# Performance work log

Measured on AMD Instinct MI355X. Metric: run time of the kernel, lower is better.

Reference implementation:

```python
import math, functools
import jax, jax.numpy as jnp
from jax import lax
import numpy as np

D_MODEL = 2048
BATCH = 2
SEQ = 4096
DEPTH = 4
DEC_BATCH = 8
DEC_SEQ = 4
PAST_LEN = 16384

D_FF = 5504
EPS = 1e-6
N_BRANCH = 4
CONV_WIDTH = 3
W_CONV = 512
ATTN_GROUPS = ((128, 1), (512, 4), (2048, 16))
HEADS_PER_GROUP = 4
ATTN_HEAD_DIM = 64
N_ATTN_HEADS = HEADS_PER_GROUP * len(ATTN_GROUPS)
W_ATTN = N_ATTN_HEADS * ATTN_HEAD_DIM
ATTN_OUT = HEADS_PER_GROUP * ATTN_HEAD_DIM
GLA_HEADS = 4
GLA_DK = 64
GLA_DV = 128
GLA_LOW_RANK = 16
GLA_TAU = 16.0
GLA_CHUNK = 64
POOL_WINDOWS = (2, 4, 8, 16)
POOL_GROUP = 128
W_POOL = POOL_GROUP * len(POOL_WINDOWS)
POOL_HIST = max(POOL_WINDOWS) - 1
IN_SIZES = (W_CONV, W_CONV, W_CONV, W_ATTN, W_ATTN, W_ATTN,
            GLA_HEADS * GLA_DK, GLA_HEADS * GLA_DK, GLA_HEADS * GLA_DV, GLA_HEADS * GLA_DV,
            GLA_LOW_RANK, W_POOL, N_BRANCH * D_MODEL)
N_IN = sum(IN_SIZES)


def rmsnorm(x, g):
    xf = x.astype(jnp.float32)
    xf = xf * lax.rsqrt(jnp.mean(xf * xf, axis=-1, keepdims=True) + EPS)
    return xf.astype(x.dtype) * g


def swiglu(x, w_gate, w_up, w_down):
    return (jax.nn.silu(x @ w_gate) * (x @ w_up)) @ w_down


def alibi_slopes():
    i = jnp.arange(1, N_ATTN_HEADS + 1, dtype=jnp.float32)
    return jnp.exp2(-8.0 * i / N_ATTN_HEADS)


def short_conv(u, buf, w):
    T = u.shape[1]
    ext = jnp.concatenate([buf.astype(u.dtype), u], axis=1)
    z = ext[:, 0:T] * w[0]
    for i in range(1, CONV_WIDTH):
        z = z + ext[:, i:i + T] * w[i]
    return z, ext[:, T:]


def pool_mix(u, buf, pos0, w_grp, scale):
    B, T, _ = u.shape
    G = len(POOL_WINDOWS)
    ext = jnp.concatenate([buf.astype(u.dtype), u], axis=1)
    cs = jnp.cumsum(ext.astype(jnp.float32), axis=1)
    cs = jnp.pad(cs, ((0, 0), (1, 0), (0, 0))).reshape(B, POOL_HIST + T + 1, G, POOL_GROUP)
    pos = (pos0 + jnp.arange(T)).astype(jnp.float32)
    hi = cs[:, POOL_HIST + 1:]
    means = []
    for g, w in enumerate(POOL_WINDOWS):
        lo = cs[:, POOL_HIST + 1 - w: POOL_HIST + 1 - w + T, g]
        cnt = jnp.minimum(float(w), pos + 1.0)
        means.append((hi[:, :, g] - lo) / cnt[None, :, None])
    d = jnp.stack(means, axis=2) - u.reshape(B, T, G, POOL_GROUP).astype(jnp.float32)
    y = jnp.einsum('btgc,gcd->btgd', d.astype(u.dtype), w_grp).reshape(B, T, W_POOL) * scale
    return y, ext[:, T:]


def dilated_attn_prompt(q, k, v, slopes, window, dil):
    B, S, H, E = q.shape
    nk = window // dil
    M = S // dil
    nb = -(-M // nk)
    Mp = nb * nk

    def sub(a):
        a = a.reshape(B, M, dil, H, E).transpose(0, 2, 1, 3, 4)
        a = jnp.pad(a, ((0, 0), (0, 0), (0, Mp - M), (0, 0), (0, 0)))
        return a.reshape(B, dil, nb, nk, H, E)

    def with_prev(a):
        prev = jnp.pad(a, ((0, 0), (0, 0), (1, 0), (0, 0), (0, 0), (0, 0)))[:, :, :-1]
        return jnp.concatenate([prev, a], axis=3)

    qb = sub(q)
    kb = with_prev(sub(k))
    vb = with_prev(sub(v))
    s = jnp.einsum('brnqhe,brnkhe->brnhqk', qb, kb).astype(jnp.float32) / math.sqrt(E)
    qi = jnp.arange(nk)[:, None]
    ki = jnp.arange(2 * nk)[None, :]
    dist = qi - ki + nk
    key_sub = jnp.arange(nb)[:, None, None] * nk + ki[None] - nk
    valid = (dist >= 0) & (dist <= nk) & (key_sub >= 0)
    s = s - slopes[:, None, None] * (dist * dil).astype(jnp.float32)
    s = jnp.where(valid[:, None], s, -jnp.inf)
    m = jnp.max(s, axis=-1, keepdims=True)
    p = jnp.exp(s - m)
    l = jnp.sum(p, axis=-1, keepdims=True)
    o = jnp.einsum('brnhqk,brnkhe->brnhqe', p, vb.astype(jnp.float32)) / l
    lse = (m + jnp.log(l))[..., 0]

    def unsub(a):
        a = jnp.moveaxis(a, 3, 4)
        a = a.reshape((B, dil, Mp) + a.shape[4:])[:, :, :M]
        return jnp.moveaxis(a, 1, 2).reshape((B, S) + a.shape[3:])

    return unsub(o), unsub(lse)


def dilated_attn_sample(q, k_all, v_all, slopes, window, dil):
    B, T, H, E = q.shape
    L = k_all.shape[1] - T
    nk = window // dil
    steps = jnp.arange(nk + 1)
    idx = L + jnp.arange(T)[:, None] - steps[None, :] * dil
    valid = idx >= 0
    idx = jnp.maximum(idx, 0)
    kk = k_all[:, idx]
    vv = v_all[:, idx]
    s = jnp.einsum('bthe,btkhe->bthk', q, kk).astype(jnp.float32) / math.sqrt(E)
    s = s - slopes[:, None] * (steps * dil).astype(jnp.float32)[None, :]
    s = jnp.where(valid[:, None, :], s, -jnp.inf)
    m = jnp.max(s, axis=-1, keepdims=True)
    p = jnp.exp(s - m)
    l = jnp.sum(p, axis=-1, keepdims=True)
    o = jnp.einsum('bthk,btkhe->bthe', p, vv.astype(jnp.float32)) / l
    lse = (m + jnp.log(l))[..., 0]
    return o, lse


def merge_groups(outs, lses):
    w = jax.nn.softmax(jnp.stack(lses, 0), axis=0)
    o = jnp.sum(w[..., None] * jnp.stack(outs, 0), axis=0)
    return o.reshape(o.shape[:2] + (-1,))


def attend_prompt(q, k, v, slopes):
    outs, lses, bufs = [], [], []
    for g, (window, dil) in enumerate(ATTN_GROUPS):
        hs = slice(g * HEADS_PER_GROUP, (g + 1) * HEADS_PER_GROUP)
        o, lse = dilated_attn_prompt(q[:, :, hs], k[:, :, hs], v[:, :, hs], slopes[hs], window, dil)
        outs.append(o)
        lses.append(lse)
        n_keep = min(window, q.shape[1])
        bufs.append(jnp.stack([k[:, -n_keep:, hs], v[:, -n_keep:, hs]], axis=2))
    return merge_groups(outs, lses).astype(q.dtype), bufs


def attend_sample(q, k, v, slopes, caches):
    outs, lses, bufs = [], [], []
    for g, (window, dil) in enumerate(ATTN_GROUPS):
        hs = slice(g * HEADS_PER_GROUP, (g + 1) * HEADS_PER_GROUP)
        buf = caches[g]
        L = buf.shape[1]
        k_all = jnp.concatenate([buf[:, :, 0].astype(k.dtype), k[:, :, hs]], axis=1)
        v_all = jnp.concatenate([buf[:, :, 1].astype(v.dtype), v[:, :, hs]], axis=1)
        o, lse = dilated_attn_sample(q[:, :, hs], k_all, v_all, slopes[hs], window, dil)
        outs.append(o)
        lses.append(lse)
        bufs.append(jnp.stack([k_all[:, -L:], v_all[:, -L:]], axis=2))
    return merge_groups(outs, lses).astype(q.dtype), bufs


def gla_chunked(q, k, v, log_a, S0):
    B, T, H, K = q.shape
    V = v.shape[-1]
    C = min(GLA_CHUNK, T)
    n = -(-T // C)
    Tp = n * C

    def blocks(a):
        a = jnp.pad(a.astype(jnp.float32), ((0, 0), (0, Tp - T), (0, 0), (0, 0)))
        return a.reshape(B, n, C, H, a.shape[-1]).transpose(1, 0, 3, 2, 4)

    qf, kf, vf = blocks(q), blocks(k), blocks(v)
    b = jnp.cumsum(blocks(log_a), axis=3)
    b_last = b[:, :, :, -1:]
    q_t = qf * jnp.exp(b)
    k_t = kf * jnp.exp(-b)
    k_end = kf * jnp.exp(b_last - b)
    mask = jnp.tril(jnp.ones((C, C), dtype=bool))
    A = jnp.where(mask, jnp.einsum('nbhtk,nbhsk->nbhts', q_t, k_t), 0.0)
    o_intra = jnp.einsum('nbhts,nbhsv->nbhtv', A, vf)
    dS = jnp.einsum('nbhsk,nbhsv->nbhkv', k_end, vf)
    decay = jnp.exp(b_last[:, :, :, 0])

    def step(S, inp):
        dec, d = inp
        return dec[..., None] * S + d, S

    S_fin, S_prev = lax.scan(step, S0.astype(jnp.float32), (decay, dS))
    o = o_intra + jnp.einsum('nbhtk,nbhkv->nbhtv', q_t, S_prev)
    o = o.transpose(1, 0, 3, 2, 4).reshape(B, Tp, H, V)[:, :T]
    return o.astype(q.dtype), S_fin.astype(S0.dtype)


def token_mix(xn, p, conv_buf, pool_buf, gla_state, pos0, attend):
    B, T, _ = xn.shape
    split_at = np.cumsum(IN_SIZES)[:-1].tolist()
    (c_b, c_c, c_h, a_q, a_k, a_v, g_q, g_k, g_v, g_r, g_lr, pool_in, gate_in) = jnp.split(
        xn @ p['w_in'], split_at, axis=-1)
    z, conv_new = short_conv(c_c * c_h, conv_buf, p['conv_w'])
    y_a = c_b * z
    hd = (B, T, N_ATTN_HEADS, ATTN_HEAD_DIM)
    q = rmsnorm(a_q.reshape(hd), p['q_gain'])
    k = rmsnorm(a_k.reshape(hd), p['k_gain'])
    y_b, win_new = attend(q, k, a_v.reshape(hd))
    gq = g_q.reshape(B, T, GLA_HEADS, GLA_DK) * (GLA_DK ** -0.5)
    gk = g_k.reshape(B, T, GLA_HEADS, GLA_DK)
    gv = g_v.reshape(B, T, GLA_HEADS, GLA_DV)
    log_a = jax.nn.log_sigmoid((g_lr @ p['gla_w_a2'] + p['gla_b_a']).astype(jnp.float32)) / GLA_TAU
    o, gla_new = gla_chunked(gq, gk, gv, log_a.reshape(B, T, GLA_HEADS, GLA_DK), gla_state)
    y_c = rmsnorm(o, p['gla_norm']).reshape(B, T, GLA_HEADS * GLA_DV) * jax.nn.silu(g_r)
    y_d, pool_new = pool_mix(pool_in, pool_buf, pos0, p['pool_w'], p['pool_scale'])
    gates = jax.nn.sigmoid(gate_in.reshape(B, T, N_BRANCH, D_MODEL))
    merged = (gates[:, :, 0] * (y_a @ p['up_a']) + gates[:, :, 1] * (y_b @ p['up_b'])
              + gates[:, :, 2] * (y_c @ p['up_c']) + gates[:, :, 3] * (y_d @ p['up_d']))
    return merged @ p['w_out'], (conv_new, win_new, gla_new, pool_new)


def decoder_layer(x, p, conv_buf, pool_buf, gla_state, pos0, attend):
    x = x + 0.5 * swiglu(rmsnorm(x, p['n_ff1']), p['ff1_gate'], p['ff1_up'], p['ff1_down'])
    mix, new_state = token_mix(rmsnorm(x, p['n_mix']), p, conv_buf, pool_buf, gla_state, pos0, attend)
    x = x + mix
    x = x + 0.5 * swiglu(rmsnorm(x, p['n_ff2']), p['ff2_gate'], p['ff2_up'], p['ff2_down'])
    return x, new_state


def setup_inputs(seed: int = 0) -> dict:
    key = jax.random.key(seed)
    keys = iter(jax.random.split(key, 40))

    def nrm(shape, scale=1.0):
        return jax.random.normal(next(keys), shape, jnp.float32) * scale

    def gain(shape):
        return 1.0 + 0.02 * jax.random.normal(next(keys), shape, jnp.float32)

    d = {}
    d['x_prompt'] = nrm((BATCH, SEQ, D_MODEL))
    d['x_sample'] = nrm((DEC_BATCH, DEC_SEQ, D_MODEL))
    d['state_conv'] = nrm((DEPTH, DEC_BATCH, CONV_WIDTH - 1, W_CONV))
    for window, _ in ATTN_GROUPS:
        d['cache_w%d_kv' % window] = nrm((DEPTH, DEC_BATCH, min(window, PAST_LEN), 2, HEADS_PER_GROUP, ATTN_HEAD_DIM))
    d['state_gla'] = nrm((DEPTH, DEC_BATCH, GLA_HEADS, GLA_DK, GLA_DV))
# ... rest of the reference not shown
```

## Files before the change

### kernel.hip

```cpp
#include <hip/hip_runtime.h>
#include <cstdio>
#include <cstdint>
#include <cstring>
#ifndef PROBE_DUP
#define PROBE_DUP 0
#endif
namespace pg8 {
#define PG8_LAS __attribute__((address_space(3)))
typedef unsigned short bf16_t;
typedef short bf16x8 __attribute__((ext_vector_type(8)));
typedef float f32x4 __attribute__((ext_vector_type(4)));
typedef unsigned u32x4 __attribute__((ext_vector_type(4)));
constexpr int BM = 256, BK = 64, HALF = 128, HTB = HALF * BK * 2  , STAGE_BYTES = 8 * HTB, NXCD = 8, WGM = 8;

__host__ __device__ __forceinline__ int lds_byte(int r, int c) { const int st = (r >> 4) * 2 + (c >> 5), rr = r & 15, cc = c & 31, ob = rr * 64 + cc * 2; return st * 1024 + (ob ^ (((ob >> 9) & 1) << 5)); }
__host__ __device__ __forceinline__ void stage_rc(int b, int& R, int& C) { const int st = b / 1024, sb = b % 1024, swz = sb ^ (((sb >> 9) & 1) << 5); R = (st >> 1) * 16 + swz / 64; C = (st & 1) * 32 + (swz % 64) / 2; }
__host__ __device__ __forceinline__ int perm32(int rho) { const int n = rho >> 4, i = rho & 15; return 8 * (i >> 2) + 4 * n + (i & 3); }

struct Unit { int pm, pn, ri; };
struct Gemm { const bf16_t* A; const bf16_t* Bt; int M, N, K; };

struct StaticOrder {
    int nM, nN, nwg, G, c, rep;
    __host__ __device__ void init(int M, int N, int G_, int c_, int rep_ = 1) { nM = M / BM; nN = N / BM; nwg = nM * nN; G = G_; c = c_; rep = rep_; }
// ... 6 lines not shown
        { const int q = nwg / NXCD, r = nwg % NXCD, xcd = wgid % NXCD, off = wgid / NXCD; wgid = (xcd < r ? xcd * (q + 1) : r * (q + 1) + (xcd - r) * q) + off; }
        const int nig = WGM * nN, gid = wgid / nig, fm = gid * WGM, gsz = (nM - fm) < WGM ? (nM - fm) : WGM;
        u.pm = fm + ((wgid % nig) % gsz); u.pn = (wgid % nig) / gsz; u.ri = (int)(L / nwg); return true;
    }
    __device__ __forceinline__ void a_ready(const Unit&) const {}
    __device__ __forceinline__ void done(const Unit&) const {}
};

template <class Epi, class Sched, bool ALIGN_EPI = false, bool SP2 = false>
__device__ __forceinline__ void gemm_phase(PG8_LAS unsigned char* lds, const Gemm g, const Sched S, const Epi E, const int tid) {
    const int wid = __builtin_amdgcn_readfirstlane(tid >> 6), lane = tid & 63, wr = wid >> 2, wc = wid & 3, fr = lane & 15, fq = lane >> 4;
    const int K = g.K, nt = K / BK;
    unsigned voffA[2], voffB[2];
#pragma unroll
    for (int i = 0; i < 2; ++i) { int R, C; stage_rc(tid * 16 + i * 8192, R, C); const int Rb = Epi::PERM ? ((R & ~31) + perm32(R & 31)) : R;
        voffA[i] = (unsigned)(R * K + C) * 2u; voffB[i] = (unsigned)(Rb * K + C) * 2u; }
    const size_t kstep = (size_t)(BK * 2);
    const size_t hstep = (size_t)HALF * K * 2;
    const size_t tstep = 2 * hstep;
    const unsigned ldsw = (unsigned)wid * 1024u;
    const int aoff = lds_byte(wr * 64 + fr, fq * 8), boff = lds_byte(wc * 32 + fr, fq * 8);
#define PG8_SA(b, h) (((b) * 2 + (h)) * HTB)
#define PG8_SB(b, h) ((4 + (b) * 2 + (h)) * HTB)
#define PG8_STAGE(bufoff, gbase, voff) do { _Pragma("unroll") for (int _i = 0; _i < 2; ++_i) \
        __builtin_amdgcn_global_load_lds((const unsigned*)((const char*)(gbase) + (voff)[_i]), (PG8_LAS unsigned*)(lds + (bufoff) + ldsw + _i * 8192), 16, 0, 0); } while (0)
#define PG8_LDA(dst, b, h) do { _Pragma("unroll") for (int m = 0; m < 4; ++m) _Pragma("unroll") for (int k = 0; k < 2; ++k) dst[m][k] = *(const PG8_LAS bf16x8*)(lds + PG8_SA(b, h) + aoff + m * 2048 + k * 1024); } while (0)
#define PG8_LDB(dst, b, h) do { _Pragma("unroll") for (int n = 0; n < 2; ++n) _Pragma("unroll") for (int k = 0; k < 2; ++k) dst[n][k] = *(const PG8_LAS bf16x8*)(lds + PG8_SB(b, h) + boff + n * 2048 + k * 1024); } while (0)
#define PG8_MMA(ai, bj, At, Bt) do { __builtin_amdgcn_s_setprio(1); _Pragma("unroll") for (int m = 0; m < 4; ++m) _Pragma("unroll") for (int n = 0; n < 2; ++n) _Pragma("unroll") for (int k = 0; k < 2; ++k) \
        acc[ai][bj][m][n] = __builtin_amdgcn_mfma_f32_16x16x32_bf16(Bt[n][k], At[m][k], acc[ai][bj][m][n], 0, 0, 0); __builtin_amdgcn_s_setprio(0); } while (0)
#define PG8_WAIT_V(n) asm volatile("s_waitcnt vmcnt(" #n ")" ::: "memory")
#define PG8_WAIT_L(n) asm volatile("s_waitcnt lgkmcnt(" #n ")" ::: "memory")
#define PG8_BAR __builtin_amdgcn_s_barrier()
#define PG8_SCHED __builtin_amdgcn_sched_barrier(0)
    Unit cur, nxt; int ui = 0;
    if (!S.next(0, cur)) return;
    f32x4 acc[2][2][4][2];
#pragma unroll
    for (int a = 0; a < 2; ++a)
#pragma unroll
        for (int b = 0; b < 2; ++b)
#pragma unroll
            for (int m = 0; m < 4; ++m)
#pragma unroll
                for (int n = 0; n < 2; ++n) acc[a][b][m][n] = (f32x4){0.f, 0.f, 0.f, 0.f};
    bf16x8 At[4][2], B0[2][2], B1[2][2];
    const char* cA = (const char*)g.A + (size_t)cur.pm * tstep; const char* cB = (const char*)g.Bt + (size_t)cur.pn * tstep;
    S.a_ready(cur);
    if constexpr (SP2) {
        PG8_STAGE(PG8_SB(0, 0), cB, voffB); PG8_STAGE(PG8_SB(0, 1), cB + hstep, voffB); PG8_STAGE(PG8_SA(0, 0), cA, voffA); PG8_STAGE(PG8_SA(0, 1), cA + hstep, voffA);
        if (wr == 1) PG8_BAR;
        PG8_WAIT_V(2); PG8_BAR;
        PG8_STAGE(PG8_SB(1, 0), cB + kstep, voffB); PG8_STAGE(PG8_SA(1, 0), cA + kstep, voffA); PG8_STAGE(PG8_SB(1, 1), cB + hstep + kstep, voffB);
        PG8_WAIT_V(6); PG8_BAR;
    } else {
        PG8_STAGE(PG8_SB(0, 0), cB, voffB); PG8_STAGE(PG8_SA(0, 0), cA, voffA); PG8_STAGE(PG8_SB(0, 1), cB + hstep, voffB); PG8_STAGE(PG8_SA(0, 1), cA + hstep, voffA);
        if (wr == 1) PG8_BAR;
        PG8_WAIT_V(4); PG8_BAR;
        PG8_STAGE(PG8_SB(1, 0), cB + kstep, voffB); PG8_STAGE(PG8_SA(1, 0), cA + kstep, voffA); PG8_STAGE(PG8_SB(1, 1), cB + hstep + kstep, voffB);
        PG8_WAIT_V(6); PG8_BAR;
    }
    for (;;) {
        const bool has_next = S.next(ui + 1, nxt);
        const char* nA = has_next ? (const char*)g.A + (size_t)nxt.pm * tstep : cA; const char* nB = has_next ? (const char*)g.Bt + (size_t)nxt.pn * tstep : cB;
        for (int t = 0; t < nt; t += 2) {
            const bool last = (t == nt - 2);
            const char* a1 = cA + (size_t)(t + 1) * kstep;
            const char* a2 = last ? nA : cA + (size_t)(t + 2) * kstep; const char* b2 = last ? nB : cB + (size_t)(t + 2) * kstep;
            const char* a3 = a2 + kstep; const char* b3 = b2 + kstep;
            if (last && has_next) S.a_ready(nxt);
            if constexpr (Epi::HAS_MID) { if (t == 8 || t == 12 || t == 20) E.mid(acc, cur, t, wr, wc, fr, fq); }
            if constexpr (SP2) {
            PG8_LDB(B0, 0, 0); PG8_LDB(B1, 0, 1); PG8_SCHED; PG8_LDA(At, 0, 0); PG8_STAGE(PG8_SA(1, 1), a1 + hstep, voffA);
            PG8_WAIT_V(8); PG8_WAIT_L(0); PG8_BAR; PG8_MMA(0, 0, At, B0); PG8_MMA(0, 1, At, B1); PG8_BAR; PG8_SCHED;
            PG8_LDA(At, 0, 1); PG8_STAGE(PG8_SB(0, 0), b2, voffB); PG8_STAGE(PG8_SB(0, 1), b2 + hstep, voffB); PG8_STAGE(PG8_SA(0, 0), a2, voffA);
            PG8_WAIT_V(8); PG8_WAIT_L(0); PG8_BAR; PG8_MMA(1, 0, At, B0); PG8_MMA(1, 1, At, B1); PG8_BAR; PG8_SCHED;
            PG8_LDB(B0, 1, 0); PG8_LDB(B1, 1, 1); PG8_SCHED; PG8_LDA(At, 1, 0); PG8_STAGE(PG8_SA(0, 1), a2 + hstep, voffA);
            PG8_WAIT_V(8); PG8_WAIT_L(0); PG8_BAR; PG8_MMA(0, 0, At, B0); PG8_MMA(0, 1, At, B1); PG8_BAR; PG8_SCHED;
            PG8_LDA(At, 1, 1); PG8_STAGE(PG8_SB(1, 0), b3, voffB); PG8_STAGE(PG8_SB(1, 1), b3 + hstep, voffB); PG8_STAGE(PG8_SA(1, 0), a3, voffA);
            PG8_WAIT_V(8); PG8_WAIT_L(0); PG8_BAR; PG8_MMA(1, 0, At, B0); PG8_MMA(1, 1, At, B1); PG8_BAR; PG8_SCHED;
            } else {
            PG8_LDB(B0, 0, 0); PG8_SCHED; PG8_LDA(At, 0, 0); PG8_STAGE(PG8_SA(1, 1), a1 + hstep, voffA);
            PG8_WAIT_L(8); PG8_BAR; PG8_WAIT_L(0); PG8_MMA(0, 0, At, B0); PG8_BAR; PG8_SCHED;
            PG8_LDB(B1, 0, 1); PG8_STAGE(PG8_SB(0, 0), b2, voffB);
            PG8_BAR; PG8_WAIT_L(0); PG8_MMA(0, 1, At, B1); PG8_BAR;
            PG8_LDA(At, 0, 1); PG8_STAGE(PG8_SA(0, 0), a2, voffA);
            PG8_BAR; PG8_WAIT_L(0); PG8_MMA(1, 0, At, B0); PG8_BAR; PG8_SCHED;
            PG8_STAGE(PG8_SB(0, 1), b2 + hstep, voffB);
            PG8_WAIT_V(6); PG8_BAR; PG8_MMA(1, 1, At, B1); PG8_BAR;
            PG8_LDB(B0, 1, 0); PG8_SCHED; PG8_LDA(At, 1, 0); PG8_STAGE(PG8_SA(0, 1), a2 + hstep, voffA);
            PG8_WAIT_L(8); PG8_BAR; PG8_WAIT_L(0); PG8_MMA(0, 0, At, B0); PG8_BAR; PG8_SCHED;
            PG8_LDB(B1, 1, 1); PG8_STAGE(PG8_SB(1, 0), b3, voffB);
            PG8_BAR; PG8_WAIT_L(0); PG8_MMA(0, 1, At, B1); PG8_BAR;
            PG8_LDA(At, 1, 1); PG8_STAGE(PG8_SA(1, 0), a3, voffA);
            PG8_BAR; PG8_WAIT_L(0); PG8_MMA(1, 0, At, B0); PG8_BAR; PG8_SCHED;
            PG8_STAGE(PG8_SB(1, 1), b3 + hstep, voffB);
            PG8_WAIT_V(6); PG8_BAR; PG8_MMA(1, 1, At, B1); PG8_BAR;
            }
        }
        if constexpr (ALIGN_EPI) { if (wr == 0) PG8_BAR; }
        if constexpr (!Epi::AFTER_DRAIN) { E(acc, cur, wr, wc, fr, fq); S.done(cur); }
        if (!has_next) break;
#pragma unroll
        for (int a = 0; a < 2; ++a)
#pragma unroll
            for (int b = 0; b < 2; ++b)
#pragma unroll
                for (int m = 0; m < 4; ++m)
#pragma unroll
                    for (int n = 0; n < 2; ++n) acc[a][b][m][n] = (f32x4){0.f, 0.f, 0.f, 0.f};
        cur = nxt; cA = nA; cB = nB; ++ui;
// ... 522 lines not shown
                    const size_t o = (size_t)(row0 + ai * 128 + m * 16) * DM + c0;
                    h16x4 r0, r1, r2, r3;
#pragma unroll
                    for (int j = 0; j < 4; ++j) {
                        const float d0 = fminf(1.0f + __expf(-acc[ai][0][m][0][j]), 16384.f), d1 = fminf(1.0f + __expf(-acc[ai][0][m][1][j]), 16384.f);
                        const float d2 = fminf(1.0f + __expf(-acc[ai][1][m][0][j]), 16384.f), d3 = fminf(1.0f + __expf(-acc[ai][1][m][1][j]), 16384.f);
                        const float i0 = __builtin_amdgcn_rcpf(d0), i1 = __builtin_amdgcn_rcpf(d1), i2 = __builtin_amdgcn_rcpf(d2), i3 = __builtin_amdgcn_rcpf(d3);
                        r0[j] = (_Float16)fminf(d1 * i0, 65504.f); r1[j] = (_Float16)fminf(d2 * i1, 65504.f); r2[j] = (_Float16)fminf(d3 * i2, 65504.f); r3[j] = (_Float16)i3;
                    }
                    EPI_ST((h16x4*)(R + o), r0); EPI_ST((h16x4*)(R + RAT_STRIDE + o), r1); EPI_ST((h16x4*)(R + 2 * RAT_STRIDE + o), r2); EPI_ST((h16x4*)(R + 3 * RAT_STRIDE + o), r3);
                }
        }
    }
};

template <class Epi>
__device__ __forceinline__ void skinny_unit(LAS unsigned char* lds, const bf16* A, const bf16* Bt, int K, int su, const Epi E, int tid, int ld = 0) {
    if (ld == 0) ld = K;
    const int lane = tid & 63, w = __builtin_amdgcn_readfirstlane(tid >> 6), fr = lane & 15, g = lane >> 4;
    const int pn = su >> 2, wc = su & 3;
    const int nh = K >> 6, h0 = (w * nh) >> 3, h1 = ((w + 1) * nh) >> 3;
    f32x4 acc[2][2][2];
#pragma unroll
    for (int bj = 0; bj < 2; ++bj)
#pragma unroll
        for (int m = 0; m < 2; ++m)
#pragma unroll
            for (int n = 0; n < 2; ++n) acc[bj][m][n] = (f32x4){0.f, 0.f, 0.f, 0.f};
    const bf16* ap = A + (size_t)(MP + fr) * ld + 16 * g;
    const bf16* bp = Bt + (size_t)(256 * pn + 32 * wc + fr) * ld + 16 * g;
    for (int hc = h0; hc < h1; hc += 4) {
        bf16x8 a[4][2][2], b[4][2][2][2];
#pragma unroll
        for (int q = 0; q < 4; ++q) {
            const int hq = (hc + q < h1) ? hc + q : h1 - 1;
#pragma unroll
            for (int s = 0; s < 2; ++s) {
#pragma unroll
                for (int m = 0; m < 2; ++m) a[q][m][s] = *(const bf16x8*)(ap + (size_t)(16 * m) * ld + 64 * hq + 8 * s);
#pragma unroll
                for (int bj = 0; bj < 2; ++bj)
#pragma unroll
                    for (int n = 0; n < 2; ++n) b[q][bj][n][s] = *(const bf16x8*)(bp + (size_t)(128 * bj + 16 * n) * ld + 64 * hq + 8 * s);
            }
        }
#pragma unroll
        for (int q = 0; q < 4; ++q) {
            const bool ok = hc + q < h1;
#pragma unroll
            for (int s = 0; s < 2; ++s)
#pragma unroll
                for (int m = 0; m < 2; ++m) {
                    bf16x8 av = a[q][m][s];
                    if (!ok) av = (bf16x8){0, 0, 0, 0, 0, 0, 0, 0};
#pragma unroll
                    for (int bj = 0; bj < 2; ++bj)
#pragma unroll
                        for (int n = 0; n < 2; ++n) acc[bj][m][n] = __builtin_amdgcn_mfma_f32_16x16x32_bf16(b[q][bj][n][s], av, acc[bj][m][n], 0, 0, 0);
// ... 28 lines not shown
    __syncthreads();
}

__device__ __forceinline__ void skinny_merge_unit(LAS unsigned char* lds, unsigned char* ws, const bf16* Y, const bf16* U, int su, int tid) {
    const int lane = tid & 63, w = __builtin_amdgcn_readfirstlane(tid >> 6), fr = lane & 15, g = lane >> 4;
    const int pn = su >> 2, wc = su & 3;
    f32x4 acc[2][2][2];
#pragma unroll
    for (int bj = 0; bj < 2; ++bj)
#pragma unroll
        for (int m = 0; m < 2; ++m)
#pragma unroll
            for (int n = 0; n < 2; ++n) acc[bj][m][n] = (f32x4){0.f, 0.f, 0.f, 0.f};
    if (w < 7) {
        const bf16* ap = Y + (size_t)(MP + fr) * YK + 16 * g + 256 * w;
        const bf16* bp = U + (size_t)(256 * pn + 32 * wc + fr) * YK + 16 * g + 256 * w;
        bf16x8 a[4][2][2], b[4][2][2][2];
#pragma unroll
        for (int q = 0; q < 4; ++q)
#pragma unroll
            for (int s2 = 0; s2 < 2; ++s2) {
#pragma unroll
                for (int m = 0; m < 2; ++m) a[q][m][s2] = *(const bf16x8*)(ap + (size_t)(16 * m) * YK + 64 * q + 8 * s2);
#pragma unroll
                for (int bj = 0; bj < 2; ++bj)
#pragma unroll
                    for (int n = 0; n < 2; ++n) b[q][bj][n][s2] = *(const bf16x8*)(bp + (size_t)(128 * bj + 16 * n) * YK + 64 * q + 8 * s2);
            }
#pragma unroll
        for (int q = 0; q < 4; ++q)
#pragma unroll
            for (int s2 = 0; s2 < 2; ++s2)
#pragma unroll
                for (int m = 0; m < 2; ++m)
#pragma unroll
                    for (int bj = 0; bj < 2; ++bj)
#pragma unroll
                        for (int n = 0; n < 2; ++n) acc[bj][m][n] = __builtin_amdgcn_mfma_f32_16x16x32_bf16(b[q][bj][n][s2], a[q][m][s2], acc[bj][m][n], 0, 0, 0);
    }
    LAS f32x4* red = (LAS f32x4*)lds;
#pragma unroll
    for (int bj = 0; bj < 2; ++bj)
// ... 33 lines not shown

constexpr int IT_GU = 344 * 32, IT_D = 64 * 86, IT_IN = 448 * 32, IT_UPA = 64 * 8, IT_UPB = 64 * 4, IT_UPC = 64 * 8, IT_UPD = 64 * 8, IT_OUT = 64 * 32;
constexpr int IT_LAYER = 2 * IT_GU + 2 * IT_D + IT_IN + IT_UPA + IT_UPB + IT_UPC + IT_UPD + IT_OUT;
static_assert(IT_LAYER == 51200, "items per layer");

constexpr int PB_LAYER = 2 * 43 * 32 + 2 * 8 * 86 + 56 * 32 + 8 * 8 + 8 * 4 + 8 * 8 + 8 * 8 + 8 * 32;
static_assert(PB_LAYER == 6400, "blocks per layer");
constexpr int PB_P = 265;
constexpr int PB_PW_OFF = 69632;
struct BDesc { const float* src; const float* gain; bf16* dst; int ldw, K, kind, perm, aux0, aux1, aux2; };

__device__ __forceinline__ void pblk_decode(LAS unsigned char* lds, bf16* WB, int blk, int wave, int lane, BDesc& D) {
    const int l = blk / PB_LAYER; int r = blk % PB_LAYER;
    const int g = lane >> 3, c4 = lane & 7, bj = g >> 2, wc = g & 3;
    bf16* wl = WB + (size_t)l * WE_LAYER;
    const float* W; const float* gn = nullptr; int ldw, S0, k0, K, T, kind = 0, perm = 0, aux0 = 0; size_t woff;
    if (r < 2 * 1376) {
        const int f = r / 1376; r -= f * 1376; T = r % 43; const int kb = r / 43;
        const float* Wg = ldp(lds, f ? 28 : 9); const float* Wu = ldp(lds, f ? 29 : 10);
        W = (bj ? Wu : Wg) + (size_t)l * DM * DFF; ldw = DFF; S0 = 128 * T + 32 * wc; k0 = 64 * kb; K = DM; perm = 1; woff = f ? WE_GU2 : WE_GU1; gn = ldp(lds, f ? 27 : 8) + (size_t)l * DM;
    } else if ((r -= 2 * 1376) < 2 * 688) {
        const int f = r / 688; r -= f * 688; T = r % 8; const int kb = r / 8;
        W = ldp(lds, f ? 30 : 11) + (size_t)l * DFF * DM; ldw = DM; S0 = 256 * T + 32 * g; k0 = 64 * kb; K = DFF; perm = 1; woff = f ? WE_D2 : WE_D1;
    } else if ((r -= 2 * 688) < 1792) {
        T = r % 56; const int kb = r / 56, pn = T;
        W = ldp(lds, 13) + (size_t)l * DM * N_IN; ldw = N_IN; k0 = 64 * kb; K = DM; perm = 1; woff = WE_IN; gn = ldp(lds, 12) + (size_t)l * DM;
        if (pn == T_Z) { kind = 1; S0 = C_LR; }
        else if (pn < T_CB) S0 = (bj ? C_CH : C_CC) + 128 * pn + 32 * wc;
        else if (pn < T_Q) S0 = C_CB + 256 * (pn - T_CB) + 32 * g;
        else if (pn < T_K) S0 = C_AQ + 256 * (pn - T_Q) + 64 * wc + 32 * bj;
        else if (pn < T_V) S0 = C_AK + 256 * (pn - T_K) + 64 * wc + 32 * bj;
        else if (pn < T_GQ) S0 = C_AV + 256 * (pn - T_V) + 32 * g;
        else if (pn == T_GQ) S0 = C_GQ + 32 * g;
        else if (pn == T_GK) S0 = C_GK + 32 * g;
        else if (pn < T_GR) S0 = C_GV + 256 * (pn - T_GV) + 32 * g;
        else if (pn < T_Z) S0 = C_GR + 256 * (pn - T_GR) + 32 * g;
        else if (pn < T_GATE) S0 = C_PIN + 256 * (pn - T_PIN) + 32 * g;
        else { S0 = C_GATE + (2 * bj + (c4 >> 2)) * 2048 + 64 * (pn - T_GATE) + 16 * wc + 4 * (c4 & 3) - 4 * c4; perm = 0; }
    } else if ((r -= 1792) < 64) { T = r % 8; const int kb = r / 8; W = ldp(lds, 22) + (size_t)l * 512 * DM; ldw = DM; S0 = 256 * T + 32 * g; k0 = 64 * kb; K = YK; perm = 1; woff = WE_UPCAT + YO_A; }
    else if ((r -= 64) < 32) { T = r % 8; const int kb = r / 8; W = ldp(lds, 23) + (size_t)l * 256 * DM; ldw = DM; S0 = 256 * T + 32 * g; k0 = 64 * kb; K = YK; perm = 1; woff = WE_UPCAT + YO_B; }
    else if ((r -= 32) < 64) { T = r % 8; const int kb = r / 8; W = ldp(lds, 24) + (size_t)l * 512 * DM; ldw = DM; S0 = 256 * T + 32 * g; k0 = 64 * kb; K = YK; perm = 1; woff = WE_UPCAT + YO_C; }
    else if ((r -= 64) < 64) { T = r % 8; const int kb = r / 8; W = ldp(lds, 25) + (size_t)l * 512 * DM; ldw = DM; S0 = 256 * T; k0 = 64 * kb; K = YK; perm = 1; woff = WE_UPCAT + YO_D; kind = 2; aux0 = kb; }
    else { r -= 64; T = r % 8; const int kb = r / 8; W = ldp(lds, 26) + (size_t)l * DM * DM; ldw = DM; S0 = 256 * T + 32 * g; k0 = 64 * kb; K = DM; perm = 1; woff = WE_OUT; }
    if (kind == 0) D.src = W + (size_t)(k0 + 8 * wave) * ldw + S0 + 4 * c4;
    else D.src = W + (size_t)k0 * ldw + S0;
    D.gain = gn ? gn + k0 + 8 * wave : nullptr;
    D.dst = wl + woff + (size_t)(256 * T) * K + k0; D.ldw = ldw; D.K = K; D.kind = kind; D.perm = perm; D.aux0 = aux0; D.aux1 = l; D.aux2 = 0;
}
__device__ __forceinline__ void pblk_load(const BDesc& D, f32x4 (&v)[8]) {
    if (D.kind != 0) return;
#pragma unroll
    for (int i = 0; i < 8; ++i) v[i] = __builtin_nontemporal_load((const f32x4*)(D.src + (size_t)i * D.ldw));
}
__device__ __forceinline__ void pblk_writeout(LAS unsigned char* lds, bf16* dst, int K, int perm, int tid) {
    LAS float* tile = (LAS float*)(lds + RING_OFF);
    const int lane = tid & 63, wave = tid >> 6;
    LDS_WAIT(); __builtin_amdgcn_s_barrier(); asm volatile("" ::: "memory");
    const int c = lane & 7;
#pragma unroll
    for (int j = 0; j < 4; ++j) {
        const int rho = (lane >> 3) + 8 * j; const int cc = perm ? pg8::perm32(rho) : rho;
        const LAS float* s = tile + (8 * c) * PB_P + 33 * wave + cc;
        u32x4 o; o.x = pk2(s[0 * PB_P], s[1 * PB_P]); o.y = pk2(s[2 * PB_P], s[3 * PB_P]); o.z = pk2(s[4 * PB_P], s[5 * PB_P]); o.w = pk2(s[6 * PB_P], s[7 * PB_P]);
        *(u32x4*)(dst + (size_t)(32 * wave + rho) * K + 8 * c) = o;
    }
    LDS_WAIT(); __builtin_amdgcn_s_barrier(); asm volatile("" ::: "memory");
}
__device__ __forceinline__ void pblk_finish(LAS unsigned char* lds, const BDesc& D, const f32x4 (&v)[8], int tid) {
    if (D.kind != 0) return;
    LAS float* tile = (LAS float*)(lds + RING_OFF);
    const int lane = tid & 63, wave = tid >> 6;
    const int g = lane >> 3, c4 = lane & 7;
#pragma unroll
    for (int i = 0; i < 8; ++i) { const float gk = D.gain ? D.gain[i] : 1.0f; LAS float* s = tile + (8 * wave + i) * PB_P + 33 * g + 4 * c4; s[0] = v[i][0] * gk; s[1] = v[i][1] * gk; s[2] = v[i][2] * gk; s[3] = v[i][3] * gk; }
    pblk_writeout(lds, D.dst, D.K, D.perm, tid);
}
__device__ __forceinline__ void prologue_specials(LAS unsigned char* lds, bf16* WB, int bid, int G, int tid) {
    LAS float* tile = (LAS float*)(lds + RING_OFF);
#pragma unroll 1
    for (int s = bid; s < DEPTH * 96; s += G) {
        const int l = s / 96, r = s % 96;
        bf16* wl = WB + (size_t)l * WE_LAYER;
        if (r < 32) {
            const int kb = r;
            const float* A2 = ldp(lds, 17) + (size_t)l * 16 * 256; const float* gmix = ldp(lds, 12) + (size_t)l * DM;
            const float* Wk = ldp(lds, 13) + (size_t)l * DM * N_IN + (size_t)(64 * kb) * N_IN + C_LR;
            const int c = tid & 255, half = tid >> 8;
            float w2[16];
#pragma unroll
            for (int q = 0; q < 16; ++q) w2[q] = A2[q * 256 + c];
#pragma unroll 4
            for (int i = 0; i < 32; ++i) {
                const int kk = 32 * half + i;
                const f32x4* a = (const f32x4*)(Wk + (size_t)kk * N_IN);
                float sum = 0.f;
#pragma unroll
                for (int q = 0; q < 4; ++q) { const f32x4 av = a[q]; sum += av[0] * w2[4 * q] + av[1] * w2[4 * q + 1] + av[2] * w2[4 * q + 2] + av[3] * w2[4 * q + 3]; }
                tile[kk * PB_P + 33 * (c >> 5) + (c & 31)] = sum * gmix[64 * kb + kk];
            }
            pblk_writeout(lds, wl + WE_IN + (size_t)(256 * T_Z) * DM + 64 * kb, DM, 1, tid);
        } else {
            const int q = r - 32, T = q % 8, kb = q / 8, gg = kb >> 1, i0 = (kb & 1) * 64;
            LAS float* pw = (LAS float*)(lds + PB_PW_OFF);
            { const f32x4* src = (const f32x4*)(ldp(lds, 20) + ((size_t)l * 4 + gg) * 128 * 128 + (size_t)i0 * 128);
              for (int e = tid; e < 64 * 32; e += NTHR) ((LAS f32x4*)pw)[e] = src[e]; }
            LDS_WAIT(); __builtin_amdgcn_s_barrier(); asm volatile("" ::: "memory");
            const int n = tid & 255, half = tid >> 8;
            const float* SC = ldp(lds, 21) + (size_t)l * 512 + gg * 128;
            const float* UD = ldp(lds, 25) + (size_t)l * 512 * DM + (size_t)(gg * 128) * DM + 256 * T + n;
            float a[32];
#pragma unroll
            for (int j = 0; j < 32; ++j) a[j] = 0.f;
#pragma unroll 2
            for (int c = 0; c < 128; ++c) {
                const float uv = UD[(size_t)c * DM] * SC[c];
#pragma unroll
                for (int j = 0; j < 32; ++j) a[j] += pw[(32 * half + j) * 128 + c] * uv;
            }
#pragma unroll
            for (int j = 0; j < 32; ++j) tile[(32 * half + j) * PB_P + 33 * (n >> 5) + (n & 31)] = a[j];
            pblk_writeout(lds, wl + WE_UPCAT + YO_D + (size_t)(256 * T) * YK + 64 * kb, YK, 1, tid);
        }
    }
}
constexpr int DEFER_WG0 = 96, DEFER_WGS = 160, DEFER_PER_WG = 7, DEFER_N = DEFER_WGS * DEFER_PER_WG;
__device__ __forceinline__ bool pblk_deferred(int blk) {
    const int l = blk / PB_LAYER, r = blk % PB_LAYER;
    if (r < 1376) return l >= 1 && r < DEFER_N;
    if (r < 2 * 1376) return (r - 1376) < DEFER_N;
    return false;
}
#define PB_STEP(CUR, VCUR, NXT2, VNXT2) { const int nx2 = idx + 2 * stride; \
        if (nx2 < count) { pblk_decode(lds, WB, first + nx2, wave, lane, NXT2); if (skip_deferred && pblk_deferred(first + nx2)) NXT2.kind = 3; pblk_load(NXT2, VNXT2); } \
        pblk_finish(lds, CUR, VCUR, tid); \
        if (idx + stride >= count) break; idx += stride; }
__device__ __forceinline__ void prologue_blocks(LAS unsigned char* lds, bf16* WB, int first, int count, int start, int stride, int tid, bool skip_deferred) {
    const int lane = tid & 63, wave = __builtin_amdgcn_readfirstlane(tid >> 6);
    BDesc A, B, C; f32x4 va[8], vb[8], vc[8];
    int idx = start;
    if (idx >= count) return;
    pblk_decode(lds, WB, first + idx, wave, lane, A); if (skip_deferred && pblk_deferred(first + idx)) A.kind = 3; pblk_load(A, va);
    B.kind = 3;
    if (idx + stride < count) { pblk_decode(lds, WB, first + idx + stride, wave, lane, B); if (skip_deferred && pblk_deferred(first + idx + stride)) B.kind = 3; pblk_load(B, vb); }
#pragma unroll 1
    for (;;) {
        PB_STEP(A, va, C, vc)
        PB_STEP(B, vb, A, va)
        PB_STEP(C, vc, B, vb)
    }
}
// ... 558 lines not shown
    { const int tid = tid0; for (int u = tid; u < (LDS_BYTES - LDSCTL_OFF) / 4; u += NTHR) ((LAS unsigned*)(lds + LDSCTL_OFF))[u] = 0u; }
    __syncthreads();
    if (tid0 == 0) {
        LAS unsigned long long* pt = (LAS unsigned long long*)(lds + PT_OFF);
#pragma unroll
        for (int i = 0; i < 31; ++i) pt[i] = (unsigned long long)args.in[i];
        pt[PT_OUT] = (unsigned long long)args.out; pt[PT_WS] = (unsigned long long)args.ws;
    }
    __syncthreads();
    if (!MK_PER_PHASE) (void)xcd_barrier_post((unsigned*)(args.ws + WS_CTL) + CW_BAR, (volatile LAS unsigned*)(lds + MISC_OFF) + 8);
    const int lo = args.ph_lo, hi = args.ph_hi;

    if (IN(0)) {
        IDS(); unsigned char* ws = WSP(); float* out = (float*)ldp(lds, PT_OUT);
        REP(0) { prologue_blocks(lds, (bf16*)(ws + WS_W), 0, DEPTH * PB_LAYER, bid, G, tid, G == 256); prologue_specials(lds, (bf16*)(ws + WS_W), G - 1 - bid, G, tid); }
        x_init_pass(ldp(lds, 0), ldp(lds, 1), (bf16*)(ws + WS_XN), (unsigned long long*)(ws + WS_CTL + CTL_SS), GW, NGW, lane);
        { const f32x4* src = (const f32x4*)ldp(lds, 7); f32x4* dst = (f32x4*)(out + OFF_POOL_S); const int per = 11 * 128;
          for (int i = GT; i < DEPTH * NB_S * per; i += NGT) { const int lb = i / per, j = i - lb * per; dst[(size_t)lb * 15 * 128 + j] = src[(size_t)lb * 15 * 128 + 4 * 128 + j]; } }
        SEAM(0);
    }

    { Ctx c; c.lds = lds; c.tid0 = tid0; c.wave0 = wave0; c.G0 = G0; c.bid0 = bid0; c.lo = lo; c.hi = hi;
#if MK_UNROLL_LAYERS
      ff_part(c, 0, 0); mixer_part(c, 0); ff_part(c, 0, 1); ff_part(c, 1, 0); mixer_part(c, 1); ff_part(c, 1, 1);
      ff_part(c, 2, 0); mixer_part(c, 2); ff_part(c, 2, 1); ff_part(c, 3, 0); mixer_part(c, 3); ff_part(c, 3, 1);
#else
      _Pragma("unroll 1") for (int l = 0; l < DEPTH; ++l) {
          _Pragma("unroll 1") for (int f = 0; f < 2; ++f) { ff_part(c, l, f); if (f == 0) mixer_part(c, l); }
      }
#endif
// ... 31 lines not shown
```

Baseline: 7.448 ms.

## Store converted weights pre-tiled in LDS layout for contiguous B-tile loads

The prologue that converts fp32 weights to bf16 now writes each 256x64 weight tile in the swizzled LDS byte layout as one contiguous 32 KB block, rather than row-major with stride K. The GEMM B-operand staging and the skinny GEMM paths then load from fixed per-thread offsets within these contiguous tiles. This is meant to make global-to-LDS loads fully sequential, avoiding strided row access and address computation. The change also adds PROBE_DUP-gated experimental duplicate prologue passes, which are off by default.

```diff
diff --git a/kernel.hip b/kernel.hip
--- a/kernel.hip
+++ b/kernel.hip
@@ -44,10 +44,11 @@
     unsigned voffA[2], voffB[2];
 #pragma unroll
     for (int i = 0; i < 2; ++i) { int R, C; stage_rc(tid * 16 + i * 8192, R, C); const int Rb = Epi::PERM ? ((R & ~31) + perm32(R & 31)) : R;
-        voffA[i] = (unsigned)(R * K + C) * 2u; voffB[i] = (unsigned)(Rb * K + C) * 2u; }
+        voffA[i] = (unsigned)(R * K + C) * 2u; voffB[i] = (unsigned)(tid * 16 + i * 8192); (void)Rb; }
     const size_t kstep = (size_t)(BK * 2);
     const size_t hstep = (size_t)HALF * K * 2;
     const size_t tstep = 2 * hstep;
+    const size_t kstepB = 32768, hstepB = 16384, tstepB = (size_t)nt * 32768;
     const unsigned ldsw = (unsigned)wid * 1024u;
     const int aoff = lds_byte(wr * 64 + fr, fq * 8), boff = lds_byte(wc * 32 + fr, fq * 8);
 #define PG8_SA(b, h) (((b) * 2 + (h)) * HTB)
@@ -74,39 +75,39 @@
 #pragma unroll
                 for (int n = 0; n < 2; ++n) acc[a][b][m][n] = (f32x4){0.f, 0.f, 0.f, 0.f};
     bf16x8 At[4][2], B0[2][2], B1[2][2];
-    const char* cA = (const char*)g.A + (size_t)cur.pm * tstep; const char* cB = (const char*)g.Bt + (size_t)cur.pn * tstep;
+    const char* cA = (const char*)g.A + (size_t)cur.pm * tstep; const char* cB = (const char*)g.Bt + (size_t)cur.pn * tstepB;
     S.a_ready(cur);
     if constexpr (SP2) {
-        PG8_STAGE(PG8_SB(0, 0), cB, voffB); PG8_STAGE(PG8_SB(0, 1), cB + hstep, voffB); PG8_STAGE(PG8_SA(0, 0), cA, voffA); PG8_STAGE(PG8_SA(0, 1), cA + hstep, voffA);
+        PG8_STAGE(PG8_SB(0, 0), cB, voffB); PG8_STAGE(PG8_SB(0, 1), cB + hstepB, voffB); PG8_STAGE(PG8_SA(0, 0), cA, voffA); PG8_STAGE(PG8_SA(0, 1), cA + hstep, voffA);
         if (wr == 1) PG8_BAR;
         PG8_WAIT_V(2); PG8_BAR;
-        PG8_STAGE(PG8_SB(1, 0), cB + kstep, voffB); PG8_STAGE(PG8_SA(1, 0), cA + kstep, voffA); PG8_STAGE(PG8_SB(1, 1), cB + hstep + kstep, voffB);
+        PG8_STAGE(PG8_SB(1, 0), cB + kstepB, voffB); PG8_STAGE(PG8_SA(1, 0), cA + kstep, voffA); PG8_STAGE(PG8_SB(1, 1), cB + hstepB + kstepB, voffB);
         PG8_WAIT_V(6); PG8_BAR;
     } else {
-        PG8_STAGE(PG8_SB(0, 0), cB, voffB); PG8_STAGE(PG8_SA(0, 0), cA, voffA); PG8_STAGE(PG8_SB(0, 1), cB + hstep, voffB); PG8_STAGE(PG8_SA(0, 1), cA + hstep, voffA);
+        PG8_STAGE(PG8_SB(0, 0), cB, voffB); PG8_STAGE(PG8_SA(0, 0), cA, voffA); PG8_STAGE(PG8_SB(0, 1), cB + hstepB, voffB); PG8_STAGE(PG8_SA(0, 1), cA + hstep, voffA);
         if (wr == 1) PG8_BAR;
         PG8_WAIT_V(4); PG8_BAR;
-        PG8_STAGE(PG8_SB(1, 0), cB + kstep, voffB); PG8_STAGE(PG8_SA(1, 0), cA + kstep, voffA); PG8_STAGE(PG8_SB(1, 1), cB + hstep + kstep, voffB);
+        PG8_STAGE(PG8_SB(1, 0), cB + kstepB, voffB); PG8_STAGE(PG8_SA(1, 0), cA + kstep, voffA); PG8_STAGE(PG8_SB(1, 1), cB + hstepB + kstepB, voffB);
         PG8_WAIT_V(6); PG8_BAR;
     }
     for (;;) {
         const bool has_next = S.next(ui + 1, nxt);
-        const char* nA = has_next ? (const char*)g.A + (size_t)nxt.pm * tstep : cA; const char* nB = has_next ? (const char*)g.Bt + (size_t)nxt.pn * tstep : cB;
+        const char* nA = has_next ? (const char*)g.A + (size_t)nxt.pm * tstep : cA; const char* nB = has_next ? (const char*)g.Bt + (size_t)nxt.pn * tstepB : cB;
         for (int t = 0; t < nt; t += 2) {
             const bool last = (t == nt - 2);
             const char* a1 = cA + (size_t)(t + 1) * kstep;
-            const char* a2 = last ? nA : cA + (size_t)(t + 2) * kstep; const char* b2 = last ? nB : cB + (size_t)(t + 2) * kstep;
-            const char* a3 = a2 + kstep; const char* b3 = b2 + kstep;
+            const char* a2 = last ? nA : cA + (size_t)(t + 2) * kstep; const char* b2 = last ? nB : cB + (size_t)(t + 2) * kstepB;
+            const char* a3 = a2 + kstep; const char* b3 = b2 + kstepB;
             if (last && has_next) S.a_ready(nxt);
             if constexpr (Epi::HAS_MID) { if (t == 8 || t == 12 || t == 20) E.mid(acc, cur, t, wr, wc, fr, fq); }
             if constexpr (SP2) {
             PG8_LDB(B0, 0, 0); PG8_LDB(B1, 0, 1); PG8_SCHED; PG8_LDA(At, 0, 0); PG8_STAGE(PG8_SA(1, 1), a1 + hstep, voffA);
             PG8_WAIT_V(8); PG8_WAIT_L(0); PG8_BAR; PG8_MMA(0, 0, At, B0); PG8_MMA(0, 1, At, B1); PG8_BAR; PG8_SCHED;
-            PG8_LDA(At, 0, 1); PG8_STAGE(PG8_SB(0, 0), b2, voffB); PG8_STAGE(PG8_SB(0, 1), b2 + hstep, voffB); PG8_STAGE(PG8_SA(0, 0), a2, voffA);
+            PG8_LDA(At, 0, 1); PG8_STAGE(PG8_SB(0, 0), b2, voffB); PG8_STAGE(PG8_SB(0, 1), b2 + hstepB, voffB); PG8_STAGE(PG8_SA(0, 0), a2, voffA);
             PG8_WAIT_V(8); PG8_WAIT_L(0); PG8_BAR; PG8_MMA(1, 0, At, B0); PG8_MMA(1, 1, At, B1); PG8_BAR; PG8_SCHED;
             PG8_LDB(B0, 1, 0); PG8_LDB(B1, 1, 1); PG8_SCHED; PG8_LDA(At, 1, 0); PG8_STAGE(PG8_SA(0, 1), a2 + hstep, voffA);
             PG8_WAIT_V(8); PG8_WAIT_L(0); PG8_BAR; PG8_MMA(0, 0, At, B0); PG8_MMA(0, 1, At, B1); PG8_BAR; PG8_SCHED;
-            PG8_LDA(At, 1, 1); PG8_STAGE(PG8_SB(1, 0), b3, voffB); PG8_STAGE(PG8_SB(1, 1), b3 + hstep, voffB); PG8_STAGE(PG8_SA(1, 0), a3, voffA);
+            PG8_LDA(At, 1, 1); PG8_STAGE(PG8_SB(1, 0), b3, voffB); PG8_STAGE(PG8_SB(1, 1), b3 + hstepB, voffB); PG8_STAGE(PG8_SA(1, 0), a3, voffA);
             PG8_WAIT_V(8); PG8_WAIT_L(0); PG8_BAR; PG8_MMA(1, 0, At, B0); PG8_MMA(1, 1, At, B1); PG8_BAR; PG8_SCHED;
             } else {
             PG8_LDB(B0, 0, 0); PG8_SCHED; PG8_LDA(At, 0, 0); PG8_STAGE(PG8_SA(1, 1), a1 + hstep, voffA);
@@ -115,7 +116,7 @@
             PG8_BAR; PG8_WAIT_L(0); PG8_MMA(0, 1, At, B1); PG8_BAR;
             PG8_LDA(At, 0, 1); PG8_STAGE(PG8_SA(0, 0), a2, voffA);
             PG8_BAR; PG8_WAIT_L(0); PG8_MMA(1, 0, At, B0); PG8_BAR; PG8_SCHED;
-            PG8_STAGE(PG8_SB(0, 1), b2 + hstep, voffB);
+            PG8_STAGE(PG8_SB(0, 1), b2 + hstepB, voffB);
             PG8_WAIT_V(6); PG8_BAR; PG8_MMA(1, 1, At, B1); PG8_BAR;
             PG8_LDB(B0, 1, 0); PG8_SCHED; PG8_LDA(At, 1, 0); PG8_STAGE(PG8_SA(0, 1), a2 + hstep, voffA);
             PG8_WAIT_L(8); PG8_BAR; PG8_WAIT_L(0); PG8_MMA(0, 0, At, B0); PG8_BAR; PG8_SCHED;
@@ -123,7 +124,7 @@
             PG8_BAR; PG8_WAIT_L(0); PG8_MMA(0, 1, At, B1); PG8_BAR;
             PG8_LDA(At, 1, 1); PG8_STAGE(PG8_SA(1, 0), a3, voffA);
             PG8_BAR; PG8_WAIT_L(0); PG8_MMA(1, 0, At, B0); PG8_BAR; PG8_SCHED;
-            PG8_STAGE(PG8_SB(1, 1), b3 + hstep, voffB);
+            PG8_STAGE(PG8_SB(1, 1), b3 + hstepB, voffB);
             PG8_WAIT_V(6); PG8_BAR; PG8_MMA(1, 1, At, B1); PG8_BAR;
             }
         }
@@ -676,6 +677,7 @@
     }
 };
 
+__device__ __forceinline__ unsigned wt_lane(int wc, int fr, int g) { return (unsigned)(wc * 4096 + (g >> 1) * 1024 + ((fr * 64 + 32 * (g & 1)) ^ ((fr >> 3) << 5))); }
 template <class Epi>
 __device__ __forceinline__ void skinny_unit(LAS unsigned char* lds, const bf16* A, const bf16* Bt, int K, int su, const Epi E, int tid, int ld = 0) {
     if (ld == 0) ld = K;
@@ -690,7 +692,7 @@
 #pragma unroll
             for (int n = 0; n < 2; ++n) acc[bj][m][n] = (f32x4){0.f, 0.f, 0.f, 0.f};
     const bf16* ap = A + (size_t)(MP + fr) * ld + 16 * g;
-    const bf16* bp = Bt + (size_t)(256 * pn + 32 * wc + fr) * ld + 16 * g;
+    const char* bp = (const char*)Bt + (size_t)pn * nh * 32768 + wt_lane(wc, fr, g);
     for (int hc = h0; hc < h1; hc += 4) {
         bf16x8 a[4][2][2], b[4][2][2][2];
 #pragma unroll
@@ -703,7 +705,7 @@
 #pragma unroll
                 for (int bj = 0; bj < 2; ++bj)
 #pragma unroll
-                    for (int n = 0; n < 2; ++n) b[q][bj][n][s] = *(const bf16x8*)(bp + (size_t)(128 * bj + 16 * n) * ld + 64 * hq + 8 * s);
+                    for (int n = 0; n < 2; ++n) b[q][bj][n][s] = *(const bf16x8*)(bp + (size_t)hq * 32768 + bj * 16384 + n * 2048 + s * 16);
             }
         }
 #pragma unroll
@@ -762,7 +764,7 @@
             for (int n = 0; n < 2; ++n) acc[bj][m][n] = (f32x4){0.f, 0.f, 0.f, 0.f};
     if (w < 7) {
         const bf16* ap = Y + (size_t)(MP + fr) * YK + 16 * g + 256 * w;
-        const bf16* bp = U + (size_t)(256 * pn + 32 * wc + fr) * YK + 16 * g + 256 * w;
+        const char* bp = (const char*)U + (size_t)(pn * (YK / 64) + 4 * w) * 32768 + wt_lane(wc, fr, g);
         bf16x8 a[4][2][2], b[4][2][2][2];
 #pragma unroll
         for (int q = 0; q < 4; ++q)
@@ -773,7 +775,7 @@
 #pragma unroll
                 for (int bj = 0; bj < 2; ++bj)
 #pragma unroll
-                    for (int n = 0; n < 2; ++n) b[q][bj][n][s2] = *(const bf16x8*)(bp + (size_t)(128 * bj + 16 * n) * YK + 64 * q + 8 * s2);
+                    for (int n = 0; n < 2; ++n) b[q][bj][n][s2] = *(const bf16x8*)(bp + (size_t)q * 32768 + bj * 16384 + n * 2048 + s2 * 16);
             }
 #pragma unroll
         for (int q = 0; q < 4; ++q)
@@ -837,7 +839,7 @@
     const int l = blk / PB_LAYER; int r = blk % PB_LAYER;
     const int g = lane >> 3, c4 = lane & 7, bj = g >> 2, wc = g & 3;
     bf16* wl = WB + (size_t)l * WE_LAYER;
-    const float* W; const float* gn = nullptr; int ldw, S0, k0, K, T, kind = 0, perm = 0, aux0 = 0; size_t woff;
+    const float* W; const float* gn = nullptr; int ldw, S0, k0, K, T, kind = 0, perm = 0, aux0 = 0, yo = 0; size_t woff;
     if (r < 2 * 1376) {
         const int f = r / 1376; r -= f * 1376; T = r % 43; const int kb = r / 43;
         const float* Wg = ldp(lds, f ? 28 : 9); const float* Wu = ldp(lds, f ? 29 : 10);
@@ -860,21 +862,22 @@
         else if (pn < T_Z) S0 = C_GR + 256 * (pn - T_GR) + 32 * g;
         else if (pn < T_GATE) S0 = C_PIN + 256 * (pn - T_PIN) + 32 * g;
         else { S0 = C_GATE + (2 * bj + (c4 >> 2)) * 2048 + 64 * (pn - T_GATE) + 16 * wc + 4 * (c4 & 3) - 4 * c4; perm = 0; }
-    } else if ((r -= 1792) < 64) { T = r % 8; const int kb = r / 8; W = ldp(lds, 22) + (size_t)l * 512 * DM; ldw = DM; S0 = 256 * T + 32 * g; k0 = 64 * kb; K = YK; perm = 1; woff = WE_UPCAT + YO_A; }
-    else if ((r -= 64) < 32) { T = r % 8; const int kb = r / 8; W = ldp(lds, 23) + (size_t)l * 256 * DM; ldw = DM; S0 = 256 * T + 32 * g; k0 = 64 * kb; K = YK; perm = 1; woff = WE_UPCAT + YO_B; }
-    else if ((r -= 32) < 64) { T = r % 8; const int kb = r / 8; W = ldp(lds, 24) + (size_t)l * 512 * DM; ldw = DM; S0 = 256 * T + 32 * g; k0 = 64 * kb; K = YK; perm = 1; woff = WE_UPCAT + YO_C; }
-    else if ((r -= 64) < 64) { T = r % 8; const int kb = r / 8; W = ldp(lds, 25) + (size_t)l * 512 * DM; ldw = DM; S0 = 256 * T; k0 = 64 * kb; K = YK; perm = 1; woff = WE_UPCAT + YO_D; kind = 2; aux0 = kb; }
+    } else if ((r -= 1792) < 64) { T = r % 8; const int kb = r / 8; W = ldp(lds, 22) + (size_t)l * 512 * DM; ldw = DM; S0 = 256 * T + 32 * g; k0 = 64 * kb; K = YK; perm = 1; woff = WE_UPCAT; yo = YO_A; }
+    else if ((r -= 64) < 32) { T = r % 8; const int kb = r / 8; W = ldp(lds, 23) + (size_t)l * 256 * DM; ldw = DM; S0 = 256 * T + 32 * g; k0 = 64 * kb; K = YK; perm = 1; woff = WE_UPCAT; yo = YO_B; }
+    else if ((r -= 32) < 64) { T = r % 8; const int kb = r / 8; W = ldp(lds, 24) + (size_t)l * 512 * DM; ldw = DM; S0 = 256 * T + 32 * g; k0 = 64 * kb; K = YK; perm = 1; woff = WE_UPCAT; yo = YO_C; }
+    else if ((r -= 64) < 64) { T = r % 8; const int kb = r / 8; W = ldp(lds, 25) + (size_t)l * 512 * DM; ldw = DM; S0 = 256 * T; k0 = 64 * kb; K = YK; perm = 1; woff = WE_UPCAT; yo = YO_D; kind = 2; aux0 = kb; }
     else { r -= 64; T = r % 8; const int kb = r / 8; W = ldp(lds, 26) + (size_t)l * DM * DM; ldw = DM; S0 = 256 * T + 32 * g; k0 = 64 * kb; K = DM; perm = 1; woff = WE_OUT; }
     if (kind == 0) D.src = W + (size_t)(k0 + 8 * wave) * ldw + S0 + 4 * c4;
     else D.src = W + (size_t)k0 * ldw + S0;
     D.gain = gn ? gn + k0 + 8 * wave : nullptr;
-    D.dst = wl + woff + (size_t)(256 * T) * K + k0; D.ldw = ldw; D.K = K; D.kind = kind; D.perm = perm; D.aux0 = aux0; D.aux1 = l; D.aux2 = 0;
+    D.dst = wl + woff + ((size_t)T * (K >> 6) + ((yo + k0) >> 6)) * 16384; D.ldw = ldw; D.K = K; D.kind = kind; D.perm = perm; D.aux0 = aux0; D.aux1 = l; D.aux2 = 0;
 }
 __device__ __forceinline__ void pblk_load(const BDesc& D, f32x4 (&v)[8]) {
     if (D.kind != 0) return;
 #pragma unroll
     for (int i = 0; i < 8; ++i) v[i] = __builtin_nontemporal_load((const f32x4*)(D.src + (size_t)i * D.ldw));
 }
+template <int MODE = 0>
 __device__ __forceinline__ void pblk_writeout(LAS unsigned char* lds, bf16* dst, int K, int perm, int tid) {
     LAS float* tile = (LAS float*)(lds + RING_OFF);
     const int lane = tid & 63, wave = tid >> 6;
@@ -885,18 +888,20 @@
         const int rho = (lane >> 3) + 8 * j; const int cc = perm ? pg8::perm32(rho) : rho;
         const LAS float* s = tile + (8 * c) * PB_P + 33 * wave + cc;
         u32x4 o; o.x = pk2(s[0 * PB_P], s[1 * PB_P]); o.y = pk2(s[2 * PB_P], s[3 * PB_P]); o.z = pk2(s[4 * PB_P], s[5 * PB_P]); o.w = pk2(s[6 * PB_P], s[7 * PB_P]);
-        *(u32x4*)(dst + (size_t)(32 * wave + rho) * K + 8 * c) = o;
+        if (MODE == 0) *(u32x4*)((char*)dst + (wave >> 2) * 16384 + pg8::lds_byte(32 * (wave & 3) + rho, 8 * c)) = o; else asm volatile("" :: "v"(o));
     }
     LDS_WAIT(); __builtin_amdgcn_s_barrier(); asm volatile("" ::: "memory");
 }
+template <int MODE = 0>
 __device__ __forceinline__ void pblk_finish(LAS unsigned char* lds, const BDesc& D, const f32x4 (&v)[8], int tid) {
     if (D.kind != 0) return;
+    if (MODE == 2) { _Pragma("unroll") for (int i = 0; i < 8; ++i) asm volatile("" :: "v"(v[i])); return; }
     LAS float* tile = (LAS float*)(lds + RING_OFF);
     const int lane = tid & 63, wave = tid >> 6;
     const int g = lane >> 3, c4 = lane & 7;
 #pragma unroll
     for (int i = 0; i < 8; ++i) { const float gk = D.gain ? D.gain[i] : 1.0f; LAS float* s = tile + (8 * wave + i) * PB_P + 33 * g + 4 * c4; s[0] = v[i][0] * gk; s[1] = v[i][1] * gk; s[2] = v[i][2] * gk; s[3] = v[i][3] * gk; }
-    pblk_writeout(lds, D.dst, D.K, D.perm, tid);
+    pblk_writeout<MODE>(lds, D.dst, D.K, D.perm, tid);
 }
 __device__ __forceinline__ void prologue_specials(LAS unsigned char* lds, bf16* WB, int bid, int G, int tid) {
     LAS float* tile = (LAS float*)(lds + RING_OFF);
@@ -921,7 +926,7 @@
                 for (int q = 0; q < 4; ++q) { const f32x4 av = a[q]; sum += av[0] * w2[4 * q] + av[1] * w2[4 * q + 1] + av[2] * w2[4 * q + 2] + av[3] * w2[4 * q + 3]; }
                 tile[kk * PB_P + 33 * (c >> 5) + (c & 31)] = sum * gmix[64 * kb + kk];
             }
-            pblk_writeout(lds, wl + WE_IN + (size_t)(256 * T_Z) * DM + 64 * kb, DM, 1, tid);
+            pblk_writeout(lds, wl + WE_IN + ((size_t)T_Z * (DM / 64) + kb) * 16384, DM, 1, tid);
         } else {
             const int q = r - 32, T = q % 8, kb = q / 8, gg = kb >> 1, i0 = (kb & 1) * 64;
             LAS float* pw = (LAS float*)(lds + PB_PW_OFF);
@@ -942,7 +947,7 @@
             }
 #pragma unroll
             for (int j = 0; j < 32; ++j) tile[(32 * half + j) * PB_P + 33 * (n >> 5) + (n & 31)] = a[j];
-            pblk_writeout(lds, wl + WE_UPCAT + YO_D + (size_t)(256 * T) * YK + 64 * kb, YK, 1, tid);
+            pblk_writeout(lds, wl + WE_UPCAT + ((size_t)T * (YK / 64) + YO_D / 64 + kb) * 16384, YK, 1, tid);
         }
     }
 }
@@ -955,8 +960,9 @@
 }
 #define PB_STEP(CUR, VCUR, NXT2, VNXT2) { const int nx2 = idx + 2 * stride; \
         if (nx2 < count) { pblk_decode(lds, WB, first + nx2, wave, lane, NXT2); if (skip_deferred && pblk_deferred(first + nx2)) NXT2.kind = 3; pblk_load(NXT2, VNXT2); } \
-        pblk_finish(lds, CUR, VCUR, tid); \
+        pblk_finish<MODE>(lds, CUR, VCUR, tid); \
         if (idx + stride >= count) break; idx += stride; }
+template <int MODE = 0>
 __device__ __forceinline__ void prologue_blocks(LAS unsigned char* lds, bf16* WB, int first, int count, int start, int stride, int tid, bool skip_deferred) {
     const int lane = tid & 63, wave = __builtin_amdgcn_readfirstlane(tid >> 6);
     BDesc A, B, C; f32x4 va[8], vb[8], vc[8];
@@ -1545,6 +1551,12 @@
     if (IN(0)) {
         IDS(); unsigned char* ws = WSP(); float* out = (float*)ldp(lds, PT_OUT);
         REP(0) { prologue_blocks(lds, (bf16*)(ws + WS_W), 0, DEPTH * PB_LAYER, bid, G, tid, G == 256); prologue_specials(lds, (bf16*)(ws + WS_W), G - 1 - bid, G, tid); }
+#if (PROBE_DUP >> 16) & 1
+        prologue_blocks<1>(lds, (bf16*)(ws + WS_W), 0, DEPTH * PB_LAYER, bid, G, tid, G == 256);
+#endif
+#if (PROBE_DUP >> 17) & 1
+        prologue_blocks<2>(lds, (bf16*)(ws + WS_W), 0, DEPTH * PB_LAYER, bid, G, tid, G == 256);
+#endif
         x_init_pass(ldp(lds, 0), ldp(lds, 1), (bf16*)(ws + WS_XN), (unsigned long long*)(ws + WS_CTL + CTL_SS), GW, NGW, lane);
         { const f32x4* src = (const f32x4*)ldp(lds, 7); f32x4* dst = (f32x4*)(out + OFF_POOL_S); const int per = 11 * 128;
           for (int i = GT; i < DEPTH * NB_S * per; i += NGT) { const int lb = i / per, j = i - lb * per; dst[(size_t)lb * 15 * 128 + j] = src[(size_t)lb * 15 * 128 + 4 * 128 + j]; } }
```

After: 7.279 ms. 1.02x faster.
